# Kernel tuning notes

Measured on AMD Instinct MI355X. Metric: run time of the kernel, lower is better.

Reference implementation:

```python
"""Hybrid bidirectional encoder trunk: DEPTH layers of a single parallel-branch mixer sub-layer.

Each layer: h = RMSNorm(x); one combined input projection of h gives q/k/v for three token
mixers, a SiLU gate path per mixer and three per-channel sigmoid merge gates.
  A: 2-D neighbourhood attention on a GRID_W-wide token grid (8 x 16 clamped window,
     learned per-head 2-D relative position bias), keys gathered per grid row.
  B: grouped-query attention, per-head RMS-normalised q/k, 2-D axial rotary
     (row / column halves), dense bidirectional, swept in 128-query blocks.
  C: dilated sliding-window attention, (window, dilation) in {(128,1),(512,4),(2048,16)},
     half of each window on either side, ALiBi distance penalty; the three groups are
     combined per position with weights proportional to their softmax denominators.
Each branch output * SiLU(gate path) -> its own projection to D_MODEL; branches merged by
sigmoid gates, one output projection, post RMSNorm, added to the residual.
Input x: (BATCH, SEQ, D_MODEL) float32. Output: (BATCH, SEQ, D_MODEL).
"""
import jax, jax.numpy as jnp
from jax import lax
import numpy as np

D_MODEL = 2048
BATCH = 2
SEQ = 8192
DEPTH = 4

HEAD_DIM = 128
GRID_W = 64
BLOCK = 128
EPS = 1e-6
NEG_INF = -1e30
NA_HEADS = 8
NA_WIN_R = 8
NA_WIN_C = 16
GQ_HEADS = 8
GKV_HEADS = 2
ROPE_BASE = 10000.0
DIL_GROUPS = ((128, 1), (512, 4), (2048, 16))
DIL_HEADS_PER_GROUP = 4
DIL_HEADS = 12
ALIBI_MAX_EXP = 8.0
WA = NA_HEADS * HEAD_DIM
WB_Q = GQ_HEADS * HEAD_DIM
WB_KV = GKV_HEADS * HEAD_DIM
WC = DIL_HEADS * HEAD_DIM
WC_OUT = DIL_HEADS_PER_GROUP * HEAD_DIM
SPLIT_SIZES = (WA, WA, WA, WB_Q, WB_KV, WB_KV, WC, WC, WC, WA, WB_Q, WC_OUT, 3 * D_MODEL)
N_IN = WA * 4 + WB_Q * 2 + WB_KV * 2 + WC * 3 + WC_OUT + 3 * D_MODEL


def rmsnorm(x, g):
    x32 = x.astype(jnp.float32)
    y = x32 * lax.rsqrt(jnp.mean(x32 * x32, axis=-1, keepdims=True) + EPS)
    return (y * g.astype(jnp.float32)).astype(x.dtype)


def rope_1d(x, pos):
    half = x.shape[-1] // 2
    freqs = ROPE_BASE ** (-jnp.arange(half, dtype=jnp.float32) / half)
    ang = pos.astype(jnp.float32)[:, None] * freqs[None, :]
    cos = jnp.cos(ang)[None, :, None, :].astype(x.dtype)
    sin = jnp.sin(ang)[None, :, None, :].astype(x.dtype)
    x1, x2 = x[..., :half], x[..., half:]
    return jnp.concatenate([x1 * cos - x2 * sin, x1 * sin + x2 * cos], axis=-1)


def axial_rope(x):
    t = jnp.arange(x.shape[1])
    half = x.shape[-1] // 2
    return jnp.concatenate([rope_1d(x[..., :half], t // GRID_W),
                            rope_1d(x[..., half:], t % GRID_W)], axis=-1)


def neighbourhood_attention(q, k, v, rpb):
    bsz, seq, heads, e = q.shape
    rows = seq // GRID_W
    kr = min(NA_WIN_R, rows)
    qg = q.reshape(bsz, rows, GRID_W, heads, e)
    kg = k.reshape(bsz, rows, GRID_W, heads, e)
    vg = v.reshape(bsz, rows, GRID_W, heads, e)
    j = jnp.arange(GRID_W)
    c = jnp.arange(GRID_W)
    cs = jnp.clip(j - NA_WIN_C // 2, 0, GRID_W - NA_WIN_C)
    col_ok = (c[None, :] >= cs[:, None]) & (c[None, :] < cs[:, None] + NA_WIN_C)
    dc_idx = jnp.clip(c[None, :] - j[:, None] + NA_WIN_C - 1, 0, 2 * NA_WIN_C - 2)
    scale = e ** -0.5

    def row_block(r):
        start = jnp.clip(r - kr // 2, 0, rows - kr)
        q_r = lax.dynamic_index_in_dim(qg, r, axis=1, keepdims=False)
        k_r = lax.dynamic_slice_in_dim(kg, start, kr, axis=1)
        v_r = lax.dynamic_slice_in_dim(vg, start, kr, axis=1)
        dr_idx = start + jnp.arange(kr) - r + NA_WIN_R - 1
        bias = rpb[:, dr_idx[None, :, None], dc_idx[:, None, :]]
        s = jnp.einsum('bjhe,bkche->bhjkc', q_r, k_r,
                       preferred_element_type=jnp.float32) * scale + bias.astype(jnp.float32)[None]
        s = jnp.where(col_ok[:, None, :], s, NEG_INF)
        p = jax.nn.softmax(s.reshape(bsz, heads, GRID_W, kr * GRID_W), axis=-1).reshape(s.shape)
        return jnp.einsum('bhjkc,bkche->bjhe', p.astype(v.dtype), v_r)

    o = lax.map(row_block, jnp.arange(rows))
    return o.transpose(1, 0, 2, 3, 4).reshape(bsz, seq, heads * e)


def gqa_attention(q, k, v):
    bsz, seq, hq, e = q.shape
    hkv = k.shape[2]
    grp = hq // hkv
    nb = seq // BLOCK
    scale = e ** -0.5
    qb = q.reshape(bsz, nb, BLOCK, hkv, grp, e).transpose(1, 0, 2, 3, 4, 5)

    def block(qi):
        s = jnp.einsum('bqkge,bske->bkgqs', qi, k, preferred_element_type=jnp.float32) * scale
        p = jax.nn.softmax(s, axis=-1)
        return jnp.einsum('bkgqs,bske->bqkge', p.astype(v.dtype), v)

    o = lax.map(block, qb)
    return o.transpose(1, 0, 2, 3, 4, 5).reshape(bsz, seq, hq * e)


def dilated_group(q, k, v, dil, reach, slopes):
    bsz, seq, hg, e = q.shape
    length = seq // dil
    nb = -(-length // BLOCK)
    lp = nb * BLOCK
    kb_len = BLOCK + 2 * reach
    scale = e ** -0.5

    def to_sub(t):
        return t.reshape(bsz, length, dil, hg, e).transpose(0, 2, 3, 1, 4)

    qs = jnp.pad(to_sub(q), ((0, 0), (0, 0), (0, 0), (0, lp - length), (0, 0)))
    qs = qs.reshape(bsz, dil, hg, nb, BLOCK, e)
    pad_kv = ((0, 0), (0, 0), (0, 0), (reach, lp - length + reach), (0, 0))
    ks = jnp.pad(to_sub(k), pad_kv)
    vs = jnp.pad(to_sub(v), pad_kv)
    idx = jnp.arange(nb)[:, None] * BLOCK + jnp.arange(kb_len)[None, :]
    kbk = ks[:, :, :, idx]
    kbv = vs[:, :, :, idx]
    lq = jnp.arange(nb)[:, None] * BLOCK + jnp.arange(BLOCK)[None, :]
    lk = idx - reach
    dist = jnp.abs(lq[:, :, None] - lk[:, None, :])
    valid = (dist <= reach) & ((lk >= 0) & (lk < length))[:, None, :]
    s = jnp.einsum('bdhnqe,bdhnke->bdhnqk', qs, kbk, preferred_element_type=jnp.float32) * scale
    s = s - slopes[:, None, None, None] * (dil * dist).astype(jnp.float32)
    s = jnp.where(valid, s, NEG_INF)
    lse = jax.nn.logsumexp(s, axis=-1)
    p = jnp.exp(s - lse[..., None])
    o = jnp.einsum('bdhnqk,bdhnke->bdhnqe', p.astype(v.dtype), kbv)
    o = o.reshape(bsz, dil, hg, lp, e)[:, :, :, :length]
    o = o.transpose(0, 3, 1, 2, 4).reshape(bsz, seq, hg, e)
    lse = lse.reshape(bsz, dil, hg, lp)[..., :length].transpose(0, 3, 1, 2).reshape(bsz, seq, hg)
    return o, lse


def dilated_mixture(q, k, v):
    bsz, seq = q.shape[0], q.shape[1]
    slopes = 2.0 ** (-ALIBI_MAX_EXP * jnp.arange(1, DIL_HEADS + 1, dtype=jnp.float32) / DIL_HEADS)
    outs, lses = [], []
    for g, (win, dil) in enumerate(DIL_GROUPS):
        sl = slice(g * DIL_HEADS_PER_GROUP, (g + 1) * DIL_HEADS_PER_GROUP)
        o, l = dilated_group(q[:, :, sl], k[:, :, sl], v[:, :, sl], dil, (win // 2) // dil, slopes[sl])
        outs.append(o)
        lses.append(l)
    wts = jax.nn.softmax(jnp.stack(lses, axis=-1), axis=-1)
    o = jnp.sum(jnp.stack(outs, axis=3) * wts[..., None].astype(q.dtype), axis=3)
    return o.reshape(bsz, seq, WC_OUT)


def setup_inputs(seed: int = 0) -> dict:
    key = jax.random.key(seed)
    ks = jax.random.split(key, 12)
    f32 = jnp.float32
    return {
        "x": jax.random.normal(ks[0], (BATCH, SEQ, D_MODEL), f32),
        "pre_norm_g": 1.0 + 0.02 * jax.random.normal(ks[1], (DEPTH, D_MODEL), f32),
        "w_in": jax.random.normal(ks[2], (DEPTH, D_MODEL, N_IN), f32) * D_MODEL ** -0.5,
        "b_gate": 0.1 * jax.random.normal(ks[3], (DEPTH, 3 * D_MODEL), f32),
        "q_norm_g": 1.0 + 0.02 * jax.random.normal(ks[4], (DEPTH, HEAD_DIM), f32),
        "k_norm_g": 1.0 + 0.02 * jax.random.normal(ks[5], (DEPTH, HEAD_DIM), f32),
        "rpb": 0.1 * jax.random.normal(ks[6], (DEPTH, NA_HEADS, 2 * NA_WIN_R - 1, 2 * NA_WIN_C - 1), f32),
        "w_branch_a": jax.random.normal(ks[7], (DEPTH, WA, D_MODEL), f32) * WA ** -0.5,
        "w_branch_b": jax.random.normal(ks[8], (DEPTH, WB_Q, D_MODEL), f32) * WB_Q ** -0.5,
        "w_branch_c": jax.random.normal(ks[9], (DEPTH, WC_OUT, D_MODEL), f32) * WC_OUT ** -0.5,
        "w_out": jax.random.normal(ks[10], (DEPTH, D_MODEL, D_MODEL), f32) * D_MODEL ** -0.5,
        "post_norm_g": 1.0 + 0.02 * jax.random.normal(ks[11], (DEPTH, D_MODEL), f32),
    }


def reference(x, pre_norm_g, w_in, b_gate, q_norm_g, k_norm_g, rpb, w_branch_a, w_branch_b,
              w_branch_c, w_out, post_norm_g):
    bsz, seq = x.shape[0], x.shape[1]
    split_points = [int(p) for p in np.cumsum(SPLIT_SIZES)[:-1]]

    def heads(t, n):
        return t.reshape(bsz, seq, n, HEAD_DIM)

    for l in range(DEPTH):
        h = rmsnorm(x, pre_norm_g[l])
        proj = jnp.einsum('bsd,dn->bsn', h, w_in[l])
        (qa, ka, va, qb, kb, vb, qc, kc, vc, za, zb, zc, gates) = jnp.split(proj, split_points, axis=-1)
        ya = neighbourhood_attention(heads(qa, NA_HEADS), heads(ka, NA_HEADS), heads(va, NA_HEADS), rpb[l])
        qb_h = axial_rope(rmsnorm(heads(qb, GQ_HEADS), q_norm_g[l]))
        kb_h = axial_rope(rmsnorm(heads(kb, GKV_HEADS), k_norm_g[l]))
        yb = gqa_attention(qb_h, kb_h, heads(vb, GKV_HEADS))
        yc = dilated_mixture(heads(qc, DIL_HEADS), heads(kc, DIL_HEADS), heads(vc, DIL_HEADS))
        g = jax.nn.sigmoid((gates + b_gate[l]).astype(jnp.float32)).astype(x.dtype)
        ga, gb, gc = jnp.split(g, 3, axis=-1)
        merged = (ga * jnp.einsum('bsw,wd->bsd', ya * jax.nn.silu(za), w_branch_a[l])
                  + gb * jnp.einsum('bsw,wd->bsd', yb * jax.nn.silu(zb), w_branch_b[l])
                  + gc * jnp.einsum('bsw,wd->bsd', yc * jax.nn.silu(zc), w_branch_c[l]))
        out = jnp.einsum('bsd,de->bse', merged, w_out[l])
        x = x + rmsnorm(out, post_norm_g[l])
    return x
```

## Files before the change

kernel.hip:

```cpp
#include <hip/hip_runtime.h>
#include <hip/hip_cooperative_groups.h>
#include <cstdio>
#include <cstdint>
namespace cg = cooperative_groups;

#ifndef PHMASK
#define PHMASK 0xff
#endif
#ifndef P2MASK
#define P2MASK 7
#endif
#ifndef PROBE_SUB
#define PROBE_SUB -1
#endif
#ifndef NA_SD
#define NA_SD 1
#endif
#ifndef NA_SIMPLE
#define NA_SIMPLE true
#endif
#ifndef DIL_SD
#define DIL_SD 1
#endif
#ifndef DIL_SIMPLE
// ... 83 lines not shown
                for (int m = 0; m < 4; ++m)
#pragma unroll
                    for (int bj = 0; bj < 2; ++bj) { const f32x4 v0 = acc[ai][bj][m][0] + bv[bj][0], v1 = acc[ai][bj][m][1] + bv[bj][1];
                        u32x4 w; w.x = cvt_pk_bf16(sigmoidf_(v0[0]), sigmoidf_(v0[1])); w.y = cvt_pk_bf16(sigmoidf_(v0[2]), sigmoidf_(v0[3]));
                        w.z = cvt_pk_bf16(sigmoidf_(v1[0]), sigmoidf_(v1[1])); w.w = cvt_pk_bf16(sigmoidf_(v1[2]), sigmoidf_(v1[3]));
                        gf[((ai * 4 + m) * 2 + bj) * 64] = w; }
            return;
        }
#pragma unroll
        for (int ai = 0; ai < 2; ++ai)
#pragma unroll
            for (int m = 0; m < 4; ++m) { bf16_t* rowp = O + (size_t)(row0 + ai * HALF + m * 16) * NIN + col0;
#pragma unroll
                for (int bj = 0; bj < 2; ++bj) { f32x4 v0 = acc[ai][bj][m][0], v1 = acc[ai][bj][m][1];
                    if (mode != 0) {
#pragma unroll
                        for (int j = 0; j < 4; ++j) { v0[j] *= sigmoidf_(v0[j]); v1[j] *= sigmoidf_(v1[j]); }
                    }
                    u32x4 w; w.x = cvt_pk_bf16(v0[0], v0[1]); w.y = cvt_pk_bf16(v0[2], v0[3]); w.z = cvt_pk_bf16(v1[0], v1[1]); w.w = cvt_pk_bf16(v1[2], v1[3]);
                    *(u32x4*)(rowp + bj * HALF) = w; } }
    }
};
struct EpiMerged {
    static constexpr bool PERM = true, HAS_MID = true;
    const u32x4* GF;
    bf16_t* O;
    __device__ __forceinline__ const u32x4* gbase(int gate, const Unit& u, int wr, int wc, int fr, int fq) const {
        return GF + ((size_t)((gate * 64 + u.pm) * 8 + u.pn) * 8 + (wr * 4 + wc)) * 1024 + fq * 16 + fr; }
    __device__ __forceinline__ void mid(f32x4 (&acc)[2][2][4][2], const Unit& u, int t, int wr, int wc, int fr, int fq) const {
        fr = opaque_v(fr); fq = opaque_v(fq);
        const int gn = (t == 16) ? 0 : 1;
        const u32x4* pa = gbase(gn, u, wr, wc, fr, fq); const u32x4* pb = gbase(gn + 1, u, wr, wc, fr, fq);
        u32x4 a0[4], b0[4], a1[4], b1[4];
#define GF_LD(A, B, H) _Pragma("unroll") for (int k = 0; k < 4; ++k) { A[k] = pa[((H) * 4 + k) * 64]; B[k] = pb[((H) * 4 + k) * 64]; }
#define GF_USE(A, B, H) _Pragma("unroll") for (int k = 0; k < 4; ++k) { const int f = (H) * 4 + k, ai = f >> 3, m = (f >> 1) & 3, bj = f & 1; \
            _Pragma("unroll") for (int q = 0; q < 4; ++q) { const float r0 = bf_lo(A[k][q]) * __builtin_amdgcn_rcpf(fmaxf(bf_lo(B[k][q]), 1e-30f)), r1 = bf_hi(A[k][q]) * __builtin_amdgcn_rcpf(fmaxf(bf_hi(B[k][q]), 1e-30f)); \
                acc[ai][bj][m][q >> 1][(q & 1) * 2] *= r0; acc[ai][bj][m][q >> 1][(q & 1) * 2 + 1] *= r1; } }
        GF_LD(a0, b0, 0) GF_LD(a1, b1, 1)
        asm volatile("" ::: "memory");
        GF_USE(a0, b0, 0) GF_LD(a0, b0, 2)
        asm volatile("" ::: "memory");
        GF_USE(a1, b1, 1) GF_LD(a1, b1, 3)
        asm volatile("" ::: "memory");
        GF_USE(a0, b0, 2)
        GF_USE(a1, b1, 3)
#undef GF_LD
#undef GF_USE
    }
    __device__ __forceinline__ void operator()(const f32x4 (&acc)[2][2][4][2], const Unit& u, int wr, int wc, int fr, int fq) const {
        fr = opaque_v(fr); fq = opaque_v(fq);
        const int row0 = u.pm * BM + wr * 64 + fr, col0 = u.pn * BM + wc * 32 + 8 * fq;
        const u32x4* pc = gbase(2, u, wr, wc, fr, fq);
#pragma unroll
        for (int h = 0; h < 1; ++h) {
            u32x4 c[16];
#pragma unroll
            for (int k = 0; k < 16; ++k) c[k] = pc[k * 64];
            asm volatile("" ::: "memory");
#pragma unroll
            for (int k = 0; k < 16; ++k) { const int f = k, ai = f >> 3, m = (f >> 1) & 3, bj = f & 1;
                bf16_t* rowp = O + (size_t)(row0 + ai * HALF + m * 16) * DM + col0; const f32x4 v0 = acc[ai][bj][m][0], v1 = acc[ai][bj][m][1];
                u32x4 w; w.x = cvt_pk_bf16(v0[0] * bf_lo(c[k].x), v0[1] * bf_hi(c[k].x)); w.y = cvt_pk_bf16(v0[2] * bf_lo(c[k].y), v0[3] * bf_hi(c[k].y));
                w.z = cvt_pk_bf16(v1[0] * bf_lo(c[k].z), v1[1] * bf_hi(c[k].z)); w.w = cvt_pk_bf16(v1[2] * bf_lo(c[k].w), v1[3] * bf_hi(c[k].w));
                *(u32x4*)(rowp + bj * HALF) = w; }
        }
    }
};
struct EpiF32 {
    static constexpr bool PERM = true, HAS_MID = false;
    bf16_t* O; int ldc;
    __device__ __forceinline__ void mid(f32x4 (&)[2][2][4][2], const Unit&, int, int, int, int, int) const {}
    __device__ __forceinline__ void operator()(const f32x4 (&acc)[2][2][4][2], const Unit& u, int wr, int wc, int fr, int fq) const {
        fr = opaque_v(fr); fq = opaque_v(fq);
        const int row0 = u.pm * BM + wr * 64 + fr, col0 = u.pn * BM + wc * 32 + 8 * fq;
#pragma unroll
        for (int ai = 0; ai < 2; ++ai)
#pragma unroll
            for (int m = 0; m < 4; ++m) { bf16_t* rowp = O + (size_t)(row0 + ai * HALF + m * 16) * ldc + col0;
#pragma unroll
                for (int bj = 0; bj < 2; ++bj) { const f32x4 v0 = acc[ai][bj][m][0], v1 = acc[ai][bj][m][1];
                    u32x4 w; w.x = cvt_pk_bf16(v0[0], v0[1]); w.y = cvt_pk_bf16(v0[2], v0[3]); w.z = cvt_pk_bf16(v1[0], v1[1]); w.w = cvt_pk_bf16(v1[2], v1[3]);
                    *(u32x4*)(rowp + bj * HALF) = w; } }
    }
};

template <class Epi, class Sched>
__device__ __forceinline__ void gemm_phase(LAS unsigned char* lds, const Gemm g, const Sched& S, const Epi& E, const int tid) {
    const int wid = __builtin_amdgcn_readfirstlane(tid >> 6), lane = tid & 63, wr = wid >> 2, wc = wid & 3, fr = lane & 15, fq = lane >> 4;
    const int K = g.K, nt = K / BK;
    unsigned voffA[2], voffB[2];
#pragma unroll
    for (int i = 0; i < 2; ++i) { int R, C; stage_rc(tid * 16 + i * 8192, R, C); const int Rb = Epi::PERM ? ((R & ~31) + perm32(R & 31)) : R;
        voffA[i] = (unsigned)(R * g.lda + C) * 2u; voffB[i] = (unsigned)(Rb * g.ldb + C) * 2u; }
    const size_t kstep = (size_t)(BK * 2);
    const size_t hstepA = (size_t)HALF * g.lda * 2, hstepB = (size_t)HALF * g.ldb * 2;
    const size_t tstepA = 2 * hstepA, tstepB = 2 * hstepB;
    const unsigned ldsw = (unsigned)wid * 1024u;
    const int aoff = lds_byte(wr * 64 + fr, fq * 8), boff = lds_byte(wc * 32 + fr, fq * 8);
#define PG8_SA(b, h) (((b) * 2 + (h)) * HTB)
#define PG8_SB(b, h) ((4 + (b) * 2 + (h)) * HTB)
#define PG8_STAGE(bufoff, gbase, voff) do { _Pragma("unroll") for (int _i = 0; _i < 2; ++_i) \
        __builtin_amdgcn_global_load_lds((const unsigned*)((const char*)(gbase) + (voff)[_i]), (LAS unsigned*)(lds + (bufoff) + ldsw + _i * 8192), 16, 0, 0); } while (0)
#define PG8_LDA(dst, b, h) do { _Pragma("unroll") for (int m = 0; m < 4; ++m) _Pragma("unroll") for (int k = 0; k < 2; ++k) dst[m][k] = *(const LAS bf16x8*)(lds + PG8_SA(b, h) + aoff + m * 2048 + k * 1024); } while (0)
#define PG8_LDB(dst, b, h) do { _Pragma("unroll") for (int n = 0; n < 2; ++n) _Pragma("unroll") for (int k = 0; k < 2; ++k) dst[n][k] = *(const LAS bf16x8*)(lds + PG8_SB(b, h) + boff + n * 2048 + k * 1024); } while (0)
#define PG8_MMA(ai, bj, At, Bt) do { __builtin_amdgcn_s_setprio(1); _Pragma("unroll") for (int m = 0; m < 4; ++m) _Pragma("unroll") for (int n = 0; n < 2; ++n) _Pragma("unroll") for (int k = 0; k < 2; ++k) \
        acc[ai][bj][m][n] = __builtin_amdgcn_mfma_f32_16x16x32_bf16(Bt[n][k], At[m][k], acc[ai][bj][m][n], 0, 0, 0); __builtin_amdgcn_s_setprio(0); } while (0)
#define PG8_WAIT_V(n) asm volatile("s_waitcnt vmcnt(" #n ")" ::: "memory")
#define PG8_WAIT_L(n) asm volatile("s_waitcnt lgkmcnt(" #n ")" ::: "memory")
#define PG8_BAR __builtin_amdgcn_s_barrier()
#define PG8_SCHED __builtin_amdgcn_sched_barrier(0)
    Unit cur, nxt; int ui = 0;
    if (!S.next(0, cur)) return;
    f32x4 acc[2][2][4][2];
// ... 170 lines not shown
  } else if constexpr (MODE == 2) {
    const int base = U.k0 + j * 64 - (U.i0 + wid * 32 + r32);
#pragma unroll
    for (int r = 0; r < 16; ++r) { const int c = crow(r, hi); const int d0 = abs(base + c), d1 = abs(base + c + 32);
      p0[r] = (d0 <= 64) ? p0[r] - U.slope * (float)d0 : NEG;
      p1[r] = (d1 <= 64) ? p1[r] - U.slope * (float)d1 : NEG; }
  }
}

template <int MODE, int SDEPTH, bool SIMPLE>
__device__ __forceinline__ void attn_body(const Unit& U, char* lds, const int tid) {
  const int wid = tid >> 6, lane = tid & 63, r32 = lane & 31, hi = lane >> 5;
  char* V_lds = lds; char* K_lds = lds + 2 * SHM_V;
  float* ws = (float*)(lds + SHM_WS) + wid * 64; float* li_l = ws; float* al_l = ws + 32;
  const float* tbl = (const float*)(lds + SHM_TBL);
  float m_reg = -1e30f, l_reg = 0; f32x16 o[4] = {}; bf16x8 qr[8];
  const bf16_t* Qw = U.Q + (long)(wid * QBLK + r32) * U.ldq + hi * 8;
#pragma unroll
  for (int d0 = 0; d0 < 8; ++d0) qr[d0] = *reinterpret_cast<const bf16x8*>(Qw + d0 * 16);
  const int sr = tid >> 4, sc = (tid & 15) * 8, vst0 = v_st(sr, sc), vst1 = v_st(32 + sr, sc);
  const int vb0 = (int)(uintptr_t)V_lds + v_rd_base(lane);
  const bf16_t* Kh = U.K; const bf16_t* Vh = U.V; const int LDK = U.ldk;
  struct { bf16x8 vs0, vs1, ks0, ks1; } sr_[SDEPTH];
#define SLOAD(i, k0) do { sr_[i].vs0 = *(const bf16x8*)(&Vh[(long)((k0) + sr) * LDK + sc]); sr_[i].vs1 = *(const bf16x8*)(&Vh[(long)((k0) + 32 + sr) * LDK + sc]); \
    sr_[i].ks0 = *(const bf16x8*)(&Kh[(long)((k0) + sr) * LDK + sc]); sr_[i].ks1 = *(const bf16x8*)(&Kh[(long)((k0) + 32 + sr) * LDK + sc]); } while (0)
#define SWRITE(b, i) do { *(bf16x8*)(V_lds + (b) * SHM_V + vst0) = sr_[i].vs0;          \
    *(bf16x8*)(V_lds + (b) * SHM_V + vst1) = sr_[i].vs1; int kc = sc * 2;               \
    *(bf16x8*)(K_lds + (b) * SHM_K + KSWZ(sr, kc)) = sr_[i].ks0;                       \
    *(bf16x8*)(K_lds + (b) * SHM_K + KSWZ(32 + sr, kc)) = sr_[i].ks1; } while (0)
#define SWAIT() do { if constexpr (SDEPTH == 2) asm volatile("s_waitcnt vmcnt(4)" ::: "memory"); else asm volatile("s_waitcnt vmcnt(0)" ::: "memory"); } while (0)
#define RESC(a) do { if (__any((a) < 1.f)) { if (hi == 0) al_l[r32] = (a); asm volatile("s_waitcnt lgkmcnt(0)" ::: "memory"); \
    _Pragma("unroll") for (int d = 0; d < 4; ++d) _Pragma("unroll") for (int r = 0; r < 16; ++r) o[d][r] *= al_l[crow(r, hi)]; } } while (0)
  bf16x8 pa0, pa1, pa2, pa3; const int NT = U.NT;
  if constexpr (SIMPLE) {
    f32x16 p0, p1; float mn, al;
    SLOAD(0, 0);
    for (int j = 0; j < NT; ++j) {
      asm volatile("s_waitcnt vmcnt(0)" ::: "memory"); __syncthreads(); SWRITE(0, 0);
      if (j + 1 < NT) SLOAD(0, (j + 1) * KVBLK);
      __syncthreads();
      bool act = true;
      if constexpr (MODE == 1) { const int qrow = U.qr + (wid >> 1), kr = U.kr0 + j, st = min(max(qrow - 4, 0), 120); act = (kr >= st) && (kr < st + 8); }
      if constexpr (MODE == 2) { const int q0 = U.i0 + wid * 32, t0 = U.k0 + j * 64; act = (t0 + 63 >= q0 - 64) && (t0 <= q0 + 31 + 64); }
      if (act) {
        qkt(p0, p1, K_lds, qr, r32, hi); amask<MODE>(p0, p1, j, U, wid, r32, hi, tbl);
        partialSM(p0, p1, m_reg, mn, al); finishSM(p0, p1, al, l_reg, pa0, pa1, pa2, pa3);
        RESC(al); SBAR();
        pv_d0(o, vb0, pa0, pa1, pa2, pa3);
      }
    }
  } else {
  f32x16 pA0, pA1, pB0, pB1; float mnA, mnB, alA, alB;
  constexpr int SE = 0, SO = SDEPTH - 1;
  SLOAD(SE, 0); if constexpr (SDEPTH == 2) SLOAD(SO, KVBLK);
  asm volatile("s_waitcnt vmcnt(0)" ::: "memory"); SWRITE(0, SE); __syncthreads();
  qkt(pA0, pA1, K_lds, qr, r32, hi); amask<MODE>(pA0, pA1, 0, U, wid, r32, hi, tbl); partialSM(pA0, pA1, m_reg, mnA, alA);
  if constexpr (SDEPTH != 2) SLOAD(SO, KVBLK);
  if constexpr (SDEPTH == 2) { if (2 < NT) SLOAD(SE, 2 * KVBLK); }
  SWAIT(); SWRITE(1, SO); __syncthreads();
  for (int j = 1; j + 1 < NT; j += 2) {
    SBAR(); qkt(pB0, pB1, K_lds + SHM_K, qr, r32, hi); amask<MODE>(pB0, pB1, j, U, wid, r32, hi, tbl);
    finishSM(pA0, pA1, alA, l_reg, pa0, pa1, pa2, pa3); SBAR();
    SLOAD(SO, (j + SDEPTH) * KVBLK); SBAR();
    pv_d0(o, vb0, pa0, pa1, pa2, pa3); partialSM(pB0, pB1, m_reg, mnB, alB);
    __syncthreads(); SWAIT(); SWRITE(0, SE);
    RESC(alB); __syncthreads();
    SBAR(); qkt(pA0, pA1, K_lds, qr, r32, hi); amask<MODE>(pA0, pA1, j + 1, U, wid, r32, hi, tbl);
    finishSM(pB0, pB1, alB, l_reg, pa0, pa1, pa2, pa3); SBAR();
    if (SDEPTH == 1 || j + 3 < NT) SLOAD(SE, (j + 1 + SDEPTH) * KVBLK); SBAR();
    pv_d0(o, vb0 + (int)SHM_V, pa0, pa1, pa2, pa3); partialSM(pA0, pA1, m_reg, mnA, alA);
    __syncthreads(); SWAIT(); SWRITE(1, SO);
    RESC(alA); __syncthreads();
  }
  SBAR(); qkt(pB0, pB1, K_lds + SHM_K, qr, r32, hi); amask<MODE>(pB0, pB1, NT - 1, U, wid, r32, hi, tbl);
  finishSM(pA0, pA1, alA, l_reg, pa0, pa1, pa2, pa3); SBAR();
  pv_d0(o, vb0, pa0, pa1, pa2, pa3); partialSM(pB0, pB1, m_reg, mnB, alB);
  __syncthreads(); RESC(alB);
  finishSM(pB0, pB1, alB, l_reg, pa0, pa1, pa2, pa3); SBAR();
  pv_d0(o, vb0 + (int)SHM_V, pa0, pa1, pa2, pa3);
  }
  if (hi == 0) li_l[r32] = l_reg; asm volatile("s_waitcnt lgkmcnt(0)" ::: "memory");
  if constexpr (MODE == 2) { if (hi == 0) U.LSE[(long)(wid * QBLK + r32) * U.ldl] = m_reg * SCALE + __logf(l_reg); }
  __syncthreads();
  constexpr int OP = 136;
  bf16_t* ol = (bf16_t*)lds + wid * (32 * OP);
#pragma unroll
  for (int r = 0; r < 16; ++r) { const float rl = __builtin_amdgcn_rcpf(li_l[crow(r, hi)]); bf16_t* op = ol + crow(r, hi) * OP + r32;
#pragma unroll
    for (int d0 = 0; d0 < 4; ++d0) op[d0 * 32] = (bf16_t)(cvt_pk_bf16(o[d0][r] * rl, 0.f) & 0xffffu); }
  asm volatile("s_waitcnt lgkmcnt(0)" ::: "memory");
  { const int cc = (lane & 15) * 8, rb = lane >> 4;
    u32x4 zz[8];
    if constexpr (MODE != 2) {
#pragma unroll
      for (int i = 0; i < 8; ++i) zz[i] = *(const u32x4*)(U.Z + (long)(wid * QBLK + rb + 4 * i) * U.ldz + cc);
    }
#pragma unroll
    for (int i = 0; i < 8; ++i) { const int row = rb + 4 * i; const long orow = wid * QBLK + row;
      u32x4 v = *(const u32x4*)(ol + row * OP + cc);
      if constexpr (MODE != 2) { const u32x4 z = zz[i];
#pragma unroll
        for (int q = 0; q < 4; ++q) v[q] = cvt_pk_bf16(bf_lo(v[q]) * bf_lo(z[q]), bf_hi(v[q]) * bf_hi(z[q])); }
      *(u32x4*)(U.O + orow * U.ldo + cc) = v; } }
#undef SLOAD
#undef SWRITE
#undef SWAIT
#undef RESC
}
}

#define XB_TMO      128
// ... 30 lines not shown
        for (unsigned j = 0; j < 16; ++j) { const unsigned c = xb_ld(&bar[XB_XCNT(j)]); sum += c; cnt += (c > 0u) ? 1u : 0u; mine = (j == x) ? c : mine; }
        if (sum == G) break;
        __builtin_amdgcn_s_sleep(1);
        if ((++sp & 255u) == 0u) { if (xb_ld(&bar[XB_TMO])) break; if (sp > XB_SPIN_CAP) { atomicAdd(&bar[XB_TMO], 1u); break; } }
    }
    nloc = mine > 0u ? mine : 1u; nx = cnt > 0u ? cnt : 1u;
}

__device__ __forceinline__ void xcd_barrier(const XcdBarrier& b) {
    asm volatile("s_waitcnt vmcnt(0)" ::: "memory");
    __syncthreads();
    if (threadIdx.x == 0) {
        unsigned* bar = b.bar;
        __builtin_amdgcn_s_waitcnt(0);
        unsigned nloc = b.st[0], nx = b.st[1];
        if (nloc == 0u) { xcd_barrier_complete(bar, b.x, nloc, nx); b.st[0] = nloc; b.st[1] = nx; }
        const unsigned old = xb_add(&bar[XB_XSUB(b.x)], 1u);
        const unsigned gen = old / nloc;
        if (old + 1u == (gen + 1u) * nloc) {
            __builtin_amdgcn_fence(__ATOMIC_RELEASE, "agent");
            asm volatile("s_waitcnt vmcnt(0)" ::: "memory");
            const unsigned og = xb_add(&bar[XB_TOP], 1u);
            const unsigned tg = og / nx;
            if (og + 1u == (tg + 1u) * nx) xb_add(&bar[XB_TOPGEN], 1u);
            else XB_SPIN(xb_ld(&bar[XB_TOPGEN]) == tg, bar);
            __builtin_amdgcn_fence(__ATOMIC_ACQUIRE, "agent");
            xb_add(&bar[XB_XGEN(b.x)], 1u);
            asm volatile("s_waitcnt vmcnt(0)" ::: "memory");
        } else {
            XB_SPIN(xb_ld(&bar[XB_XGEN(b.x)]) == gen, bar);
            __builtin_amdgcn_fence(__ATOMIC_ACQUIRE, "agent");
            asm volatile("s_waitcnt vmcnt(0)" ::: "memory");
        }
    }
    __syncthreads();
}


constexpr int LDS_BYTES = 128 * 1024 + 256;
static_assert(att::SHM_ATTN <= 128 * 1024 && pg8::STAGE_BYTES <= 128 * 1024 && XCD_BAR_WORDS * 4 <= 16384, "LDS");
struct Args { const float* in[12]; float* out; unsigned char* ws; int ph_lo, ph_hi; };
constexpr int NPHASE = 1 + 6 * DEPTH;

__device__ __forceinline__ float wave_sum(float v) {
#pragma unroll
  for (int o = 1; o < 64; o <<= 1) v += __shfl_xor(v, o);
  return v;
}
struct TrItem { const float* W; bf16_t* WT; int N, ldt, koff, item; };
__device__ __forceinline__ void tr_load(const TrItem& t, int lane, float (&v)[32]) {
  const int nblk = t.N / 32, kb = t.item / nblk, nb = t.item % nblk, k0 = 64 * kb, n0 = 32 * nb;
  const float* p = t.W + (size_t)(k0 + (lane >> 5)) * t.N + n0 + (lane & 31);
#pragma unroll
  for (int i = 0; i < 32; ++i) v[i] = p[(size_t)(2 * i) * t.N];
}
__device__ __forceinline__ void tr_finish(const TrItem& t, int lane, const float (&v)[32], LAS float* scr) {
  const int nblk = t.N / 32, kb = t.item / nblk, nb = t.item % nblk, k0 = 64 * kb, n0 = 32 * nb;
#pragma unroll
  for (int i = 0; i < 32; ++i) scr[(2 * i + (lane >> 5)) * 33 + (lane & 31)] = v[i];
  asm volatile("s_waitcnt lgkmcnt(0)" ::: "memory");
  const int c = lane & 7;
#pragma unroll
  for (int j = 0; j < 4; ++j) { const int n = (lane >> 3) + 8 * j; const LAS float* sp = scr + (8 * c) * 33 + n;
    u32x4 o; o.x = cvt_pk_bf16(sp[0 * 33], sp[1 * 33]); o.y = cvt_pk_bf16(sp[2 * 33], sp[3 * 33]); o.z = cvt_pk_bf16(sp[4 * 33], sp[5 * 33]); o.w = cvt_pk_bf16(sp[6 * 33], sp[7 * 33]);
    *(u32x4*)(t.WT + (size_t)(n0 + n) * t.ldt + t.koff + k0 + 8 * c) = o; }
  asm volatile("s_waitcnt lgkmcnt(0)" ::: "memory");
}

constexpr int I_IN = (DM / 64) * (NIN / 32), I_A = (1024 / 64) * (DM / 32), I_C = (512 / 64) * (DM / 32), I_O = (DM / 64) * (DM / 32);
constexpr int I_L = I_IN + 2 * I_A + I_C + I_O;
#define PH_LOCALS \
  const int tid = opaque_v(wave_s * 64 + (int)__builtin_amdgcn_mbcnt_hi(~0u, __builtin_amdgcn_mbcnt_lo(~0u, 0u))), wave = tid >> 6, lane = tid & 63; \
  const int G = opaque_si((int)gridDim.x), cu = opaque_si((int)blockIdx.x); \
  const int gw = cu * 8 + wave, NGW = G * 8; \
  unsigned char* ws = a.ws + (size_t)(unsigned)opaque_si(0);     \
  bf16_t* WinT = (bf16_t*)(ws + WS_WIN); bf16_t* WbrT = (bf16_t*)(ws + WS_WBR); bf16_t* WoutT = (bf16_t*)(ws + WS_WOUT); \
  bf16_t* H = (bf16_t*)(ws + WS_H); bf16_t* PROJ = (bf16_t*)(ws + WS_PROJ); bf16_t* Y = (bf16_t*)(ws + WS_Y); \
  bf16_t* QBc = (bf16_t*)(ws + WS_QB); bf16_t* KBc = (bf16_t*)(ws + WS_KB); bf16_t* VBc = (bf16_t*)(ws + WS_VB); \
  bf16_t* OC = (bf16_t*)(ws + WS_OC); float* LSE = (float*)(ws + WS_LSE); bf16_t* MRG = (bf16_t*)(ws + WS_MRG); float* OUTF = (float*)(ws + WS_OUT); \
  const float* x_in = a.in[0]; const float* pre_g = a.in[1]; const float* w_in = a.in[2]; const float* b_gate = a.in[3]; \
  const float* qn_g = a.in[4]; const float* kn_g = a.in[5]; const float* rpb = a.in[6]; \
  const float* w_a = a.in[7]; const float* w_b = a.in[8]; const float* w_c = a.in[9]; const float* w_out = a.in[10]; const float* post_g = a.in[11]; \
  float* X = a.out;
__global__ void __launch_bounds__(512) mega(Args a) {
  extern __shared__ __attribute__((aligned(16))) char shm[];
  LAS unsigned char* lds = (LAS unsigned char*)shm;
  cg::grid_group grid = cg::this_grid();
  volatile LAS unsigned* xst = (volatile LAS unsigned*)(lds + 128 * 1024);
  if (threadIdx.x == 0) { xst[0] = 0u; xst[1] = 0u; xst[2] = 0u; xst[3] = 0u; }
  __syncthreads();
  const XcdBarrier xb = xcd_barrier_post((unsigned*)(a.ws + WS_BAR), xst);
  if (a.ph_hi - a.ph_lo > 1) grid.sync();
  const int wave_s = __builtin_amdgcn_readfirstlane((int)threadIdx.x >> 6);

  if ((PHMASK & 1) && a.ph_lo == 0) {
      PH_LOCALS
      LAS float* scr = (LAS float*)(lds + wave * 16384);
      { f32x4 gg[8];
#pragma unroll
        for (int j = 0; j < 8; ++j) gg[j] = ((const f32x4*)pre_g)[64 * j + lane];
        for (int m0 = gw; m0 < MT; m0 += 2 * NGW) {
          f32x4 v[2][8];
#pragma unroll
          for (int h = 0; h < 2; ++h) { const int m = m0 + h * NGW; const f32x4* xr = (const f32x4*)(x_in + (size_t)(m < MT ? m : m0) * DM) + lane;
#pragma unroll
            for (int j = 0; j < 8; ++j) v[h][j] = xr[64 * j]; }
#pragma unroll
          for (int h = 0; h < 2; ++h) { const int m = m0 + h * NGW; if (m < MT) {
            f32x4* xo = (f32x4*)(X + (size_t)m * DM) + lane; float s = 0.f;
#pragma unroll
            for (int j = 0; j < 8; ++j) { xo[64 * j] = v[h][j]; s += (v[h][j].x * v[h][j].x + v[h][j].y * v[h][j].y) + (v[h][j].z * v[h][j].z + v[h][j].w * v[h][j].w); }
            const float r = rsqrtf(wave_sum(s) * (1.f / DM) + EPS);
            u32x2* ho = (u32x2*)(H + (size_t)m * DM) + lane;
#pragma unroll
            for (int j = 0; j < 8; ++j) { const f32x4 g = gg[j]; u32x2 w; w.x = cvt_pk_bf16(v[h][j].x * r * g.x, v[h][j].y * r * g.y); w.y = cvt_pk_bf16(v[h][j].z * r * g.z, v[h][j].w * r * g.w); ho[64 * j] = w; }
          } }
        }
      }
  }
  for (int ph = a.ph_lo; ph < a.ph_hi; ++ph) {
    if (ph > a.ph_lo) xcd_barrier(xb);
    {
      const int sub0 = ph > 0 ? (ph - 1) % 6 : -1, lyr = ph > 0 ? (ph - 1) / 6 + 1 : 0;
      const int Gs = opaque_si((int)gridDim.x), cus = opaque_si((int)blockIdx.x);
      const int nwg_in = (MT / 256) * (NIN / 256), rem = nwg_in % Gs;
      const bool all = (ph == 0), part = (sub0 == 0 && lyr < DEPTH && rem > 0 && cus >= rem);
      if ((PHMASK & 1) && (all || part)) {
        PH_LOCALS
        LAS float* scr = (LAS float*)(lds + wave * 16384);
        const int gwi = all ? gw : (cu - rem) * 8 + wave, nwi = all ? NGW : (G - rem) * 8;
#define TR_DEC(IT, T) TrItem T; { const int l_ = lyr; int r_ = (IT) - lyr * I_L; \
          if (r_ < I_IN) { T.W = w_in + (size_t)l_ * DM * NIN; T.WT = WinT + (size_t)l_ * NIN * DM; T.N = NIN; T.ldt = DM; T.koff = 0; } \
          else if ((r_ -= I_IN) < I_A) { T.W = w_a + (size_t)l_ * 1024 * DM; T.WT = WbrT + (size_t)l_ * DM * YW; T.N = DM; T.ldt = YW; T.koff = 0; } \
          else if ((r_ -= I_A) < I_A) { T.W = w_b + (size_t)l_ * 1024 * DM; T.WT = WbrT + (size_t)l_ * DM * YW; T.N = DM; T.ldt = YW; T.koff = 1024; } \
          else if ((r_ -= I_A) < I_C) { T.W = w_c + (size_t)l_ * 512 * DM; T.WT = WbrT + (size_t)l_ * DM * YW; T.N = DM; T.ldt = YW; T.koff = 2048; } \
          else { r_ -= I_C; T.W = w_out + (size_t)l_ * DM * DM; T.WT = WoutT + (size_t)l_ * DM * DM; T.N = DM; T.ldt = DM; T.koff = 0; } \
          T.item = r_; }
        const int it_end = (lyr + 1) * I_L;
        for (int it = lyr * I_L + gwi; it < it_end; it += 2 * nwi) {
          const bool h1 = it + nwi < it_end;
          float v0[32], v1[32];
          TR_DEC(it, T0) TR_DEC(h1 ? it + nwi : it, T1)
          tr_load(T0, lane, v0); tr_load(T1, lane, v1);
          tr_finish(T0, lane, v0, scr);
          if (h1) tr_finish(T1, lane, v1, scr);
        }
#undef TR_DEC
        __syncthreads();
      }
    }
    const int nrep = (PROBE_SUB == 6 ? ph == 0 : (ph > 0 && (ph - 1) % 6 == PROBE_SUB)) ? 2 : 1;
    for (int rep = 0; rep < nrep; ++rep) {
    if (rep) xcd_barrier(xb);
    if (ph == 0) {
    } else {
    const int l = (ph - 1) / 6, sub = (ph - 1) % 6;
    if ((PHMASK & 2) && sub == 0) {
      PH_LOCALS
      pg8::Gemm g{H, WinT + (size_t)l * NIN * DM, MT, NIN, DM, DM, DM};
      pg8::StaticOrder S; S.init(MT, NIN, G, cu);
      pg8::EpiProj E{PROJ, b_gate + (size_t)l * 3 * DM, (u32x4*)(ws + WS_GF)};
      pg8::gemm_phase<pg8::EpiProj, pg8::StaticOrder>(lds, g, S, E, tid);
    } else if ((PHMASK & 4) && sub == 1) {
      PH_LOCALS
      if (P2MASK & 1) {
        const int sb = lane >> 4, u = lane & 15;
        auto prep_item = [&](const int it, const u32x4 raw) {
          const int tok = it / 3, quad = it % 3, hh = quad * 4 + sb, b = tok >> 13, s = tok & (SEQ - 1);
          float xv[8];
#pragma unroll
// ... 16 lines not shown
              const int fi = (u & 3) * 8 + j;
              const float rev = pos * __builtin_amdgcn_exp2f(-0.41524101186092029f * (float)fi) * 0.15915494309189535f;
              const float cs = __builtin_amdgcn_cosf(rev), sn = __builtin_amdgcn_sinf(rev);
              yv[j] = upper ? (p * sn + y * cs) : (y * cs - p * sn);
            }
#pragma unroll
            for (int q = 0; q < 4; ++q) ov[q] = cvt_pk_bf16(yv[2 * q], yv[2 * q + 1]);
          }
          bf16_t* dst = hh < 8 ? QBc + ((size_t)(b * 8 + hh) * SEQ + s) * 128 : (hh < 10 ? KBc + ((size_t)(b * 2 + hh - 8) * SEQ + s) * 128 : VBc + ((size_t)(b * 2 + hh - 10) * SEQ + s) * 128);
          *(u32x4*)(dst + u * 8) = ov;
        };
        auto prep_src = [&](const int it) { const int tok = it / 3, hh = (it % 3) * 4 + sb; return (const u32x4*)(PROJ + (size_t)tok * NIN + C_QB + hh * 128 + u * 8); };
        int it0 = gw;
        for (; it0 + 3 * NGW < MT * 3; it0 += 4 * NGW) {
          const u32x4 r0 = *prep_src(it0), r1 = *prep_src(it0 + NGW), r2 = *prep_src(it0 + 2 * NGW), r3 = *prep_src(it0 + 3 * NGW);
          prep_item(it0, r0); prep_item(it0 + NGW, r1); prep_item(it0 + 2 * NGW, r2); prep_item(it0 + 3 * NGW, r3);
        }
        for (; it0 < MT * 3; it0 += NGW) prep_item(it0, *prep_src(it0));
      }
      if (P2MASK & 2) for (int un = cu; un < NB * 8 * 32; un += G) {
        const int qb = un & 31, h = (un >> 5) & 7, b = un >> 8;
        const int r0 = qb * 4, kr0 = min(max(r0 - 4, 0), 120), krl = min(max(r0 + 3 - 4, 0), 120) + 7;
        __syncthreads();
        if (tid < 465) ((float*)(shm + att::SHM_TBL))[tid] = rpb[(size_t)(l * 8 + h) * 465 + tid] * att::ISCALE;
        att::Unit U{};
        const size_t tq = (size_t)b * SEQ + r0 * 64, tk = (size_t)b * SEQ + kr0 * 64;
        U.Q = PROJ + tq * NIN + C_QA + h * 128; U.K = PROJ + tk * NIN + C_KA + h * 128; U.V = PROJ + tk * NIN + C_VA + h * 128;
        U.ldq = NIN; U.ldk = NIN; U.NT = krl - kr0 + 1;
        U.O = Y + tq * YW + h * 128; U.ldo = YW; U.Z = PROJ + tq * NIN + C_ZA + h * 128; U.ldz = NIN;
        U.qr = r0; U.kr0 = kr0;
        att::attn_body<1, NA_SD, NA_SIMPLE>(U, shm, opaque_v(tid));
      }
      if (P2MASK & 4) for (int un = cu; un < 3 * NB * 4 * 32; un += G) {
        const int qbi = un & 31, hg = (un >> 5) & 3, b = (un >> 7) & 1, g = un >> 8;
        const int dil = g == 0 ? 1 : (g == 1 ? 4 : 16), L = SEQ / dil, npc = L / 256, c = qbi / npc, i0 = (qbi % npc) * 256;
        const int k0 = max(i0 - 64, 0), kend = min(i0 + 320, L), head = g * 4 + hg;
        __syncthreads();
        att::Unit U{};
        const size_t tq = (size_t)b * SEQ + (size_t)i0 * dil + c, tk = (size_t)b * SEQ + (size_t)k0 * dil + c;
        U.Q = PROJ + tq * NIN + C_QC + head * 128; U.K = PROJ + tk * NIN + C_KC + head * 128; U.V = PROJ + tk * NIN + C_VC + head * 128;
        U.ldq = NIN * dil; U.ldk = NIN * dil; U.NT = (kend - k0) >> 6;
        U.O = OC + ((size_t)g * MT + tq) * 512 + hg * 128; U.ldo = 512 * dil;
        U.LSE = LSE + ((size_t)g * MT + tq) * 4 + hg; U.ldl = 4 * dil;
        U.i0 = i0; U.k0 = k0; U.slope = exp2f(-8.f * (float)(head + 1) / 12.f) * (float)dil * att::ISCALE;
        att::attn_body<2, DIL_SD, DIL_SIMPLE>(U, shm, opaque_v(tid));
      }
    } else if ((PHMASK & 8) && sub == 2) {
      PH_LOCALS
      {
        const int hg = lane >> 4, e8 = (lane & 15) * 8;
        struct MixIn { float l0, l1, l2; u32x4 o0, o1, o2, z; };
        auto mix_load = [&](const int tok) { MixIn m;
          m.l0 = LSE[((size_t)0 * MT + tok) * 4 + hg]; m.l1 = LSE[((size_t)1 * MT + tok) * 4 + hg]; m.l2 = LSE[((size_t)2 * MT + tok) * 4 + hg];
          m.o0 = *(const u32x4*)(OC + ((size_t)0 * MT + tok) * 512 + hg * 128 + e8); m.o1 = *(const u32x4*)(OC + ((size_t)1 * MT + tok) * 512 + hg * 128 + e8);
          m.o2 = *(const u32x4*)(OC + ((size_t)2 * MT + tok) * 512 + hg * 128 + e8); m.z = *(const u32x4*)(PROJ + (size_t)tok * NIN + C_ZC + hg * 128 + e8); return m; };
        auto mix_item = [&](const int tok, const MixIn& m) {
          const float mx = fmaxf(m.l0, fmaxf(m.l1, m.l2)), e0 = __expf(m.l0 - mx), e1 = __expf(m.l1 - mx), e2 = __expf(m.l2 - mx), inv = 1.f / (e0 + e1 + e2);
          const float w0 = e0 * inv, w1 = e1 * inv, w2 = e2 * inv;
          u32x4 w;
#pragma unroll
          for (int q = 0; q < 4; ++q) { const float lo = (w0 * bf_lo(m.o0[q]) + w1 * bf_lo(m.o1[q]) + w2 * bf_lo(m.o2[q])) * bf_lo(m.z[q]), hi_ = (w0 * bf_hi(m.o0[q]) + w1 * bf_hi(m.o1[q]) + w2 * bf_hi(m.o2[q])) * bf_hi(m.z[q]); w[q] = cvt_pk_bf16(lo, hi_); }
          *(u32x4*)(Y + (size_t)tok * YW + 2048 + hg * 128 + e8) = w; };
        int tok0 = gw;
        for (; tok0 + 3 * NGW < MT; tok0 += 4 * NGW) {
          const MixIn m0 = mix_load(tok0), m1 = mix_load(tok0 + NGW), m2 = mix_load(tok0 + 2 * NGW), m3 = mix_load(tok0 + 3 * NGW);
          mix_item(tok0, m0); mix_item(tok0 + NGW, m1); mix_item(tok0 + 2 * NGW, m2); mix_item(tok0 + 3 * NGW, m3);
        }
        for (; tok0 < MT; tok0 += NGW) mix_item(tok0, mix_load(tok0));
      }
      for (int i = 0;; ++i) {
        const int un = i * G + cu; if (un >= NB * 8 * 32) break;
        const int h = un & 7, qb = (un >> 3) & 31, b = un >> 8;
        __syncthreads();
        att::Unit U{};
        const size_t tq = (size_t)b * SEQ + qb * 256;
        U.Q = QBc + ((size_t)(b * 8 + h) * SEQ + qb * 256) * 128; U.K = KBc + (size_t)(b * 2 + (h >> 2)) * SEQ * 128; U.V = VBc + (size_t)(b * 2 + (h >> 2)) * SEQ * 128;
        U.ldq = 128; U.ldk = 128; U.NT = SEQ / 64;
        U.O = Y + tq * YW + 1024 + h * 128; U.ldo = YW; U.Z = PROJ + tq * NIN + C_ZB + h * 128; U.ldz = NIN;
        att::attn_body<0, 2, false>(U, shm, opaque_v(tid));
      }
    } else if ((PHMASK & 16) && sub == 3) {
      PH_LOCALS
      pg8::Gemm g{Y, WbrT + (size_t)l * DM * YW, MT, DM, YW, YW, YW};
      pg8::StaticOrder S; S.init(MT, DM, G, cu);
      pg8::EpiMerged E{(const u32x4*)(ws + WS_GF), MRG};
      pg8::gemm_phase<pg8::EpiMerged, pg8::StaticOrder>(lds, g, S, E, tid);
    } else if ((PHMASK & 32) && sub == 4) {
      PH_LOCALS
      pg8::Gemm g{MRG, WoutT + (size_t)l * DM * DM, MT, DM, DM, DM, DM};
      pg8::StaticOrder S; S.init(MT, DM, G, cu);
      pg8::EpiF32 E{(bf16_t*)OUTF, DM};
      pg8::gemm_phase<pg8::EpiF32, pg8::StaticOrder>(lds, g, S, E, tid);
    } else if (PHMASK & 64) {
      PH_LOCALS
      f32x4 gpost[8], gpre[8];
#pragma unroll
      for (int j = 0; j < 8; ++j) { const int e4 = 128 * (j >> 1) + 2 * lane + (j & 1);
        gpost[j] = ((const f32x4*)(post_g + (size_t)l * DM))[e4];
        gpre[j] = ((const f32x4*)(pre_g + (size_t)(l + 1 < DEPTH ? l + 1 : l) * DM))[e4]; }
      for (int m0 = gw; m0 < MT; m0 += 2 * NGW) {
        f32x4 v[2][8], xv[2][8];
#pragma unroll
        for (int h = 0; h < 2; ++h) { const size_t m = (size_t)m0 + (size_t)h * NGW; const u32x4* orow = (const u32x4*)((const bf16_t*)OUTF + m * DM) + lane; const f32x4* xi = (const f32x4*)(X + m * DM) + 2 * lane;
#pragma unroll
          for (int jj = 0; jj < 4; ++jj) { const u32x4 w = orow[64 * jj];
            v[h][2 * jj] = (f32x4){bf_lo(w.x), bf_hi(w.x), bf_lo(w.y), bf_hi(w.y)}; v[h][2 * jj + 1] = (f32x4){bf_lo(w.z), bf_hi(w.z), bf_lo(w.w), bf_hi(w.w)};
            xv[h][2 * jj] = xi[128 * jj]; xv[h][2 * jj + 1] = xi[128 * jj + 1]; } }
#pragma unroll
        for (int h = 0; h < 2; ++h) { const size_t m = (size_t)m0 + (size_t)h * NGW; f32x4* xo = (f32x4*)(X + m * DM) + 2 * lane;
          float s = 0.f;
#pragma unroll
          for (int j = 0; j < 8; ++j) s += (v[h][j].x * v[h][j].x + v[h][j].y * v[h][j].y) + (v[h][j].z * v[h][j].z + v[h][j].w * v[h][j].w);
          const float r = rsqrtf(wave_sum(s) * (1.f / DM) + EPS);
          float s2 = 0.f;
#pragma unroll
          for (int j = 0; j < 8; ++j) { const int e4 = 128 * (j >> 1) + 2 * lane + (j & 1);
            const f32x4 g = gpost[j]; (void)e4;
            v[h][j] = xv[h][j] + v[h][j] * r * g; xo[128 * (j >> 1) + (j & 1)] = v[h][j]; s2 += (v[h][j].x * v[h][j].x + v[h][j].y * v[h][j].y) + (v[h][j].z * v[h][j].z + v[h][j].w * v[h][j].w); }
          if (l + 1 < DEPTH) {
            const float r2 = rsqrtf(wave_sum(s2) * (1.f / DM) + EPS);
            u32x4* ho = (u32x4*)(H + m * DM) + lane;
#pragma unroll
            for (int jj = 0; jj < 4; ++jj) { const f32x4 g0 = gpre[2 * jj], g1 = gpre[2 * jj + 1];
              const f32x4 a0 = v[h][2 * jj], a1 = v[h][2 * jj + 1]; u32x4 w;
              w.x = cvt_pk_bf16(a0.x * r2 * g0.x, a0.y * r2 * g0.y); w.y = cvt_pk_bf16(a0.z * r2 * g0.z, a0.w * r2 * g0.w);
              w.z = cvt_pk_bf16(a1.x * r2 * g1.x, a1.y * r2 * g1.y); w.w = cvt_pk_bf16(a1.z * r2 * g1.z, a1.w * r2 * g1.w); ho[64 * jj] = w; }
          }
        }
      }
    }
    }
    }
  }
}

extern "C" void kernel_launch(void* const* d_in, const int* in_sizes, int n_in, void* d_out, int out_size, void* d_ws, size_t ws_size, hipStream_t stream) {
  static int grid = 0;
  if (grid == 0) {
    if (n_in != 12 || in_sizes[0] != MT * DM || out_size != MT * DM || ws_size < WS_END) {
      fprintf(stderr, "kernel_launch: shape mismatch n_in %d in0 %d out %d ws %zu (need %zu)\n", n_in, n_in > 0 ? in_sizes[0] : -1, out_size, ws_size, (size_t)WS_END); grid = -1; return; }
    int dev = 0, cus = 0, per_cu = 0;
    hipGetDevice(&dev); hipDeviceGetAttribute(&cus, hipDeviceAttributeMultiprocessorCount, dev);
    if (hipFuncSetAttribute((const void*)mega, hipFuncAttributeMaxDynamicSharedMemorySize, LDS_BYTES) != hipSuccess) { fprintf(stderr, "kernel_launch: hipFuncSetAttribute failed\n"); grid = -1; return; }
    if (hipOccupancyMaxActiveBlocksPerMultiprocessor(&per_cu, (const void*)mega, 512, LDS_BYTES) != hipSuccess || per_cu < 1) { fprintf(stderr, "kernel_launch: occupancy query gave %d\n", per_cu); per_cu = 1; }
    (void)hipGetLastError();
    if (cus < 256) { fprintf(stderr, "kernel_launch: built for a 256-CU device, found %d CUs\n", cus); grid = -1; return; }
    grid = 256;
    fprintf(stderr, "kernel_launch: cus %d per_cu %d grid %d\n", cus, per_cu, grid);
  }
  if (grid < 0) return;
  if (hipMemsetAsync((char*)d_ws + WS_BAR, 0, 16384, stream) != hipSuccess) { fprintf(stderr, "kernel_launch: memset of the barrier words failed\n"); return; }
  Args a{};
  for (int i = 0; i < 12; ++i) a.in[i] = (const float*)d_in[i];
  a.out = (float*)d_out; a.ws = (unsigned char*)d_ws;
#if MK_ONE_LAUNCH
  a.ph_lo = 0; a.ph_hi = NPHASE;
  void* args[] = {&a};
  hipError_t e = hipLaunchCooperativeKernel((const void*)mega, dim3(grid), dim3(512), args, LDS_BYTES, stream);
  if (e != hipSuccess) fprintf(stderr, "kernel_launch: cooperative launch failed: %s (grid %d)\n", hipGetErrorString(e), grid);
#else
// ... 7 lines not shown
```

Measured before the change: 9.064 ms.

## Use nontemporal loads for streaming reads and split gate epilogue loads

Several streaming global reads (weight transpose loads, dilated-mixture partial outputs, output-projection results and the residual in the post-norm phase, and the input in the prologue norm) become nontemporal loads so they bypass cache retention. The gated GEMM epilogue now loads its multiplier tiles in two halves of 8 instead of one batch of 16, which lowers register pressure but exposes more latency. The initial RMSNorm phase drops its two-rows-per-iteration batching in favour of a simpler one-row loop. The attention prologue reorders the second K/V stage prefetch so it is issued after the first QK^T instead of before the first wait. These are mixed, small tweaks that trade memory-level parallelism against cache pollution and register use.

```diff
diff --git a/kernel.hip b/kernel.hip
--- a/kernel.hip
+++ b/kernel.hip
@@ -159,13 +159,13 @@
         const int row0 = u.pm * BM + wr * 64 + fr, col0 = u.pn * BM + wc * 32 + 8 * fq;
         const u32x4* pc = gbase(2, u, wr, wc, fr, fq);
 #pragma unroll
-        for (int h = 0; h < 1; ++h) {
-            u32x4 c[16];
-#pragma unroll
-            for (int k = 0; k < 16; ++k) c[k] = pc[k * 64];
+        for (int h = 0; h < 2; ++h) {
+            u32x4 c[8];
+#pragma unroll
+            for (int k = 0; k < 8; ++k) c[k] = pc[(h * 8 + k) * 64];
             asm volatile("" ::: "memory");
 #pragma unroll
-            for (int k = 0; k < 16; ++k) { const int f = k, ai = f >> 3, m = (f >> 1) & 3, bj = f & 1;
+            for (int k = 0; k < 8; ++k) { const int f = h * 8 + k, ai = f >> 3, m = (f >> 1) & 3, bj = f & 1;
                 bf16_t* rowp = O + (size_t)(row0 + ai * HALF + m * 16) * DM + col0; const f32x4 v0 = acc[ai][bj][m][0], v1 = acc[ai][bj][m][1];
                 u32x4 w; w.x = cvt_pk_bf16(v0[0] * bf_lo(c[k].x), v0[1] * bf_hi(c[k].x)); w.y = cvt_pk_bf16(v0[2] * bf_lo(c[k].y), v0[3] * bf_hi(c[k].y));
                 w.z = cvt_pk_bf16(v1[0] * bf_lo(c[k].z), v1[1] * bf_hi(c[k].z)); w.w = cvt_pk_bf16(v1[2] * bf_lo(c[k].w), v1[3] * bf_hi(c[k].w));
@@ -442,11 +442,9 @@
   } else {
   f32x16 pA0, pA1, pB0, pB1; float mnA, mnB, alA, alB;
   constexpr int SE = 0, SO = SDEPTH - 1;
-  SLOAD(SE, 0); if constexpr (SDEPTH == 2) SLOAD(SO, KVBLK);
-  asm volatile("s_waitcnt vmcnt(0)" ::: "memory"); SWRITE(0, SE); __syncthreads();
+  SLOAD(SE, 0); asm volatile("s_waitcnt vmcnt(0)" ::: "memory"); SWRITE(0, SE); __syncthreads();
   qkt(pA0, pA1, K_lds, qr, r32, hi); amask<MODE>(pA0, pA1, 0, U, wid, r32, hi, tbl); partialSM(pA0, pA1, m_reg, mnA, alA);
-  if constexpr (SDEPTH != 2) SLOAD(SO, KVBLK);
-  if constexpr (SDEPTH == 2) { if (2 < NT) SLOAD(SE, 2 * KVBLK); }
+  SLOAD(SO, KVBLK); if constexpr (SDEPTH == 2) { if (2 < NT) SLOAD(SE, 2 * KVBLK); }
   SWAIT(); SWRITE(1, SO); __syncthreads();
   for (int j = 1; j + 1 < NT; j += 2) {
     SBAR(); qkt(pB0, pB1, K_lds + SHM_K, qr, r32, hi); amask<MODE>(pB0, pB1, j, U, wid, r32, hi, tbl);
@@ -583,7 +581,7 @@
   const int nblk = t.N / 32, kb = t.item / nblk, nb = t.item % nblk, k0 = 64 * kb, n0 = 32 * nb;
   const float* p = t.W + (size_t)(k0 + (lane >> 5)) * t.N + n0 + (lane & 31);
 #pragma unroll
-  for (int i = 0; i < 32; ++i) v[i] = p[(size_t)(2 * i) * t.N];
+  for (int i = 0; i < 32; ++i) v[i] = __builtin_nontemporal_load(p + (size_t)(2 * i) * t.N);
 }
 __device__ __forceinline__ void tr_finish(const TrItem& t, int lane, const float (&v)[32], LAS float* scr) {
   const int nblk = t.N / 32, kb = t.item / nblk, nb = t.item % nblk, k0 = 64 * kb, n0 = 32 * nb;
@@ -627,26 +625,17 @@
   if ((PHMASK & 1) && a.ph_lo == 0) {
       PH_LOCALS
       LAS float* scr = (LAS float*)(lds + wave * 16384);
-      { f32x4 gg[8];
-#pragma unroll
-        for (int j = 0; j < 8; ++j) gg[j] = ((const f32x4*)pre_g)[64 * j + lane];
-        for (int m0 = gw; m0 < MT; m0 += 2 * NGW) {
-          f32x4 v[2][8];
-#pragma unroll
-          for (int h = 0; h < 2; ++h) { const int m = m0 + h * NGW; const f32x4* xr = (const f32x4*)(x_in + (size_t)(m < MT ? m : m0) * DM) + lane;
-#pragma unroll
-            for (int j = 0; j < 8; ++j) v[h][j] = xr[64 * j]; }
-#pragma unroll
-          for (int h = 0; h < 2; ++h) { const int m = m0 + h * NGW; if (m < MT) {
-            f32x4* xo = (f32x4*)(X + (size_t)m * DM) + lane; float s = 0.f;
-#pragma unroll
-            for (int j = 0; j < 8; ++j) { xo[64 * j] = v[h][j]; s += (v[h][j].x * v[h][j].x + v[h][j].y * v[h][j].y) + (v[h][j].z * v[h][j].z + v[h][j].w * v[h][j].w); }
-            const float r = rsqrtf(wave_sum(s) * (1.f / DM) + EPS);
-            u32x2* ho = (u32x2*)(H + (size_t)m * DM) + lane;
-#pragma unroll
-            for (int j = 0; j < 8; ++j) { const f32x4 g = gg[j]; u32x2 w; w.x = cvt_pk_bf16(v[h][j].x * r * g.x, v[h][j].y * r * g.y); w.y = cvt_pk_bf16(v[h][j].z * r * g.z, v[h][j].w * r * g.w); ho[64 * j] = w; }
-          } }
-        }
+      for (int m = gw; m < MT; m += NGW) {
+        const f32x4* xr = (const f32x4*)(x_in + (size_t)m * DM) + lane; f32x4* xo = (f32x4*)(X + (size_t)m * DM) + lane;
+        f32x4 v[8], gg[8]; float s = 0.f;
+#pragma unroll
+        for (int j = 0; j < 8; ++j) { v[j] = __builtin_nontemporal_load(xr + 64 * j); gg[j] = ((const f32x4*)pre_g)[64 * j + lane]; }
+#pragma unroll
+        for (int j = 0; j < 8; ++j) { xo[64 * j] = v[j]; s += (v[j].x * v[j].x + v[j].y * v[j].y) + (v[j].z * v[j].z + v[j].w * v[j].w); }
+        const float r = rsqrtf(wave_sum(s) * (1.f / DM) + EPS);
+        u32x2* ho = (u32x2*)(H + (size_t)m * DM) + lane;
+#pragma unroll
+        for (int j = 0; j < 8; ++j) { const f32x4 g = gg[j]; u32x2 w; w.x = cvt_pk_bf16(v[j].x * r * g.x, v[j].y * r * g.y); w.y = cvt_pk_bf16(v[j].z * r * g.z, v[j].w * r * g.w); ho[64 * j] = w; }
       }
   }
   for (int ph = a.ph_lo; ph < a.ph_hi; ++ph) {
@@ -769,8 +758,8 @@
         struct MixIn { float l0, l1, l2; u32x4 o0, o1, o2, z; };
         auto mix_load = [&](const int tok) { MixIn m;
           m.l0 = LSE[((size_t)0 * MT + tok) * 4 + hg]; m.l1 = LSE[((size_t)1 * MT + tok) * 4 + hg]; m.l2 = LSE[((size_t)2 * MT + tok) * 4 + hg];
-          m.o0 = *(const u32x4*)(OC + ((size_t)0 * MT + tok) * 512 + hg * 128 + e8); m.o1 = *(const u32x4*)(OC + ((size_t)1 * MT + tok) * 512 + hg * 128 + e8);
-          m.o2 = *(const u32x4*)(OC + ((size_t)2 * MT + tok) * 512 + hg * 128 + e8); m.z = *(const u32x4*)(PROJ + (size_t)tok * NIN + C_ZC + hg * 128 + e8); return m; };
+          m.o0 = __builtin_nontemporal_load((const u32x4*)(OC + ((size_t)0 * MT + tok) * 512 + hg * 128 + e8)); m.o1 = __builtin_nontemporal_load((const u32x4*)(OC + ((size_t)1 * MT + tok) * 512 + hg * 128 + e8));
+          m.o2 = __builtin_nontemporal_load((const u32x4*)(OC + ((size_t)2 * MT + tok) * 512 + hg * 128 + e8)); m.z = *(const u32x4*)(PROJ + (size_t)tok * NIN + C_ZC + hg * 128 + e8); return m; };
         auto mix_item = [&](const int tok, const MixIn& m) {
           const float mx = fmaxf(m.l0, fmaxf(m.l1, m.l2)), e0 = __expf(m.l0 - mx), e1 = __expf(m.l1 - mx), e2 = __expf(m.l2 - mx), inv = 1.f / (e0 + e1 + e2);
           const float w0 = e0 * inv, w1 = e1 * inv, w2 = e2 * inv;
@@ -820,9 +809,9 @@
 #pragma unroll
         for (int h = 0; h < 2; ++h) { const size_t m = (size_t)m0 + (size_t)h * NGW; const u32x4* orow = (const u32x4*)((const bf16_t*)OUTF + m * DM) + lane; const f32x4* xi = (const f32x4*)(X + m * DM) + 2 * lane;
 #pragma unroll
-          for (int jj = 0; jj < 4; ++jj) { const u32x4 w = orow[64 * jj];
+          for (int jj = 0; jj < 4; ++jj) { const u32x4 w = __builtin_nontemporal_load(orow + 64 * jj);
             v[h][2 * jj] = (f32x4){bf_lo(w.x), bf_hi(w.x), bf_lo(w.y), bf_hi(w.y)}; v[h][2 * jj + 1] = (f32x4){bf_lo(w.z), bf_hi(w.z), bf_lo(w.w), bf_hi(w.w)};
-            xv[h][2 * jj] = xi[128 * jj]; xv[h][2 * jj + 1] = xi[128 * jj + 1]; } }
+            xv[h][2 * jj] = __builtin_nontemporal_load(xi + 128 * jj); xv[h][2 * jj + 1] = __builtin_nontemporal_load(xi + 128 * jj + 1); } }
 #pragma unroll
         for (int h = 0; h < 2; ++h) { const size_t m = (size_t)m0 + (size_t)h * NGW; f32x4* xo = (f32x4*)(X + m * DM) + 2 * lane;
           float s = 0.f;
```

Measured after the change: 9.032 ms (median of 2 runs). About the same (-0.3%).
